# Kernel optimization log

Hardware: AMD Instinct MI355X
Metric: run time of the kernel (lower is better)

Reference implementation:

```python
import math
import jax, jax.numpy as jnp
from jax import lax
import numpy as np

D_MODEL = 1024
BATCH = 8
SEQ = 2048
DEPTH = 2
DEC_BATCH = 128
DEC_SEQ = 1
PAST_LEN = 16384

N_EVEN = (DEPTH + 1) // 2
N_ODD = DEPTH // 2
MH = 4
MLSTM_DIM = D_MODEL
MDK = MLSTM_DIM // MH
MDV = MLSTM_DIM // MH
GATE_CAP = 15.0
SSM_DIM = D_MODEL
SP = 64
SH = SSM_DIM // SP
SG = 2
SN = 128
CONV_W = 4
CONV_DIM = SSM_DIM + 2 * SG * SN
IN_DIM = 4 * MLSTM_DIM + 2 * MH + SSM_DIM + CONV_DIM + SH
MIX_DIM = MLSTM_DIM + SSM_DIM
POOL_WINDOWS = (2, 4, 8, 16)
POOL_GROUPS = 4
POOL_C = D_MODEL // POOL_GROUPS
POOL_BUF = max(POOL_WINDOWS) - 1
FF = -(-8 * D_MODEL // (3 * 256)) * 256
CHUNK = 64
EPS = 1e-6


F32 = jnp.float32


def _rmsnorm(x, g):
    xf = x.astype(F32)
    y = xf * lax.rsqrt(jnp.mean(xf * xf, axis=-1, keepdims=True) + EPS)
    return (y * g.astype(F32)).astype(x.dtype)


def _softcap(x):
    return GATE_CAP * jnp.tanh(x / GATE_CAP)


def _chunk_len(t):
    return CHUNK if t % CHUNK == 0 else t


def _mlstm(q, k, v, logi, logf, c0, n0, m0):
    B, T, H, DK = q.shape
    DV = v.shape[-1]
    L = _chunk_len(T)
    NC = T // L

    def blk(a):
        a = a.reshape((B, NC, L, H) + a.shape[3:])
        return a.transpose((1, 0, 3, 2) + tuple(range(4, a.ndim)))

    mask = jnp.tril(jnp.ones((L, L), bool))

    def step(carry, inp):
        c, n, m = carry
        qc, kc, vc, li, lf = inp
        b = jnp.cumsum(lf, axis=-1)
        dlog = jnp.where(mask, b[..., :, None] - b[..., None, :] + li[..., None, :], -jnp.inf)
        inter = b + m[..., None]
        mt = jnp.maximum(inter, jnp.max(dlog, axis=-1))
        s = jnp.einsum('bhtd,bhsd->bhts', qc, kc) * jnp.exp(dlog - mt[..., None])
        iw = jnp.exp(inter - mt)
        num = jnp.einsum('bhts,bhsv->bhtv', s, vc) + iw[..., None] * jnp.einsum('bhtd,bhdv->bhtv', qc, c)
        den = jnp.sum(s, axis=-1) + iw * jnp.einsum('bhtd,bhd->bht', qc, n)
        h = num / jnp.maximum(jnp.abs(den), jnp.exp(-mt))[..., None]
        bl = b[..., -1]
        g = bl[..., None] - b + li
        m_new = jnp.maximum(bl + m, jnp.max(g, axis=-1))
        w = jnp.exp(g - m_new[..., None])
        dec = jnp.exp(bl + m - m_new)
        c_new = dec[..., None, None] * c + jnp.einsum('bhs,bhsd,bhsv->bhdv', w, kc, vc)
        n_new = dec[..., None] * n + jnp.einsum('bhs,bhsd->bhd', w, kc)
        return (c_new, n_new, m_new), h

    xs = (blk(q.astype(F32)), blk(k.astype(F32)), blk(v.astype(F32)), blk(logi), blk(logf))
    (c, n, m), h = lax.scan(step, (c0.astype(F32), n0.astype(F32), m0.astype(F32)), xs)
    h = h.transpose(1, 0, 3, 2, 4).reshape(B, T, H, DV)
    return h, c, n, m


def _ssd(x, dt, a, bm, cm, h0):
    B, T, H, P = x.shape
    G, N = bm.shape[2], bm.shape[3]
    E = H // G
    L = _chunk_len(T)
    NC = T // L
    xb = x.astype(F32).reshape(B, NC, L, G, E, P).transpose(1, 0, 3, 4, 2, 5)
    dtb = dt.reshape(B, NC, L, G, E).transpose(1, 0, 3, 4, 2)
    ab = a.reshape(B, NC, L, G, E).transpose(1, 0, 3, 4, 2)
    bb = bm.astype(F32).reshape(B, NC, L, G, N).transpose(1, 0, 3, 2, 4)
    cb = cm.astype(F32).reshape(B, NC, L, G, N).transpose(1, 0, 3, 2, 4)
    mask = jnp.tril(jnp.ones((L, L), bool))

    def step(h, inp):
        xc, dtc, ac, bc, cc = inp
        cum = jnp.cumsum(ac, axis=-1)
        decay = jnp.exp(jnp.where(mask, cum[..., :, None] - cum[..., None, :], -jnp.inf))
        w = jnp.einsum('bgtn,bgsn->bgts', cc, bc)[:, :, None] * decay * dtc[..., None, :]
        y = jnp.einsum('bgets,bgesp->bgetp', w, xc) + jnp.exp(cum)[..., None] * jnp.einsum('bgtn,bgepn->bgetp', cc, h)
        wend = jnp.exp(cum[..., -1:] - cum) * dtc
        h_new = jnp.exp(cum[..., -1])[..., None, None] * h + jnp.einsum('bges,bgesp,bgsn->bgepn', wend, xc, bc)
        return h_new, y

    h, y = lax.scan(step, h0.astype(F32).reshape(B, G, E, P, N), (xb, dtb, ab, bb, cb))
    y = y.transpose(1, 0, 4, 2, 3, 5).reshape(B, T, H, P)
    return y, h.reshape(B, H, P, N)


def _causal_conv(xbc, buf, w, b):
    T = xbc.shape[1]
    ext = jnp.concatenate([buf.astype(xbc.dtype), xbc], axis=1)
    y = sum(ext[:, j:j + T] * w[j] for j in range(CONV_W)) + b
    return jax.nn.silu(y), ext[:, -(CONV_W - 1):]


def _mixer_ab(u, c0, n0, m0, h0, cbuf, w_in, b_ig, b_fg, g_mh, conv_w, conv_b, dt_bias, a_log, d_skip, g_ssm, w_out):
    B, T, _ = u.shape
    proj = jnp.einsum('btd,de->bte', u, w_in)
    sizes = (MLSTM_DIM, MLSTM_DIM, MLSTM_DIM, MLSTM_DIM, MH, MH, SSM_DIM, CONV_DIM, SH)
    q, k, v, o, ig, fg, z, xbc, dtr = jnp.split(proj, np.cumsum(sizes)[:-1].tolist(), axis=-1)
    logi = _softcap(ig.astype(F32) + b_ig.astype(F32))
    logf = jax.nn.log_sigmoid(_softcap(fg.astype(F32) + b_fg.astype(F32)))
    hq = q.reshape(B, T, MH, MDK) * (MDK ** -0.5)
    h, c, n, m = _mlstm(hq, k.reshape(B, T, MH, MDK), v.reshape(B, T, MH, MDV), logi, logf, c0, n0, m0)
    h = _rmsnorm(h.astype(u.dtype), g_mh.reshape(MH, MDV)).reshape(B, T, MLSTM_DIM) * jax.nn.sigmoid(o)
    xbc, cbuf_new = _causal_conv(xbc, cbuf, conv_w, conv_b)
    xs, bm, cm = jnp.split(xbc, [SSM_DIM, SSM_DIM + SG * SN], axis=-1)
    dt = jax.nn.softplus(dtr.astype(F32) + dt_bias.astype(F32))
    A = -jnp.exp(a_log.astype(F32))
    xh = xs.reshape(B, T, SH, SP)
    y, hs = _ssd(xh, dt, dt * A, bm.reshape(B, T, SG, SN), cm.reshape(B, T, SG, SN), h0)
    y = (y + d_skip.astype(F32)[:, None] * xh.astype(F32)).astype(u.dtype).reshape(B, T, SSM_DIM) * jax.nn.silu(z)
    y = _rmsnorm(y.reshape(B, T, SG, SSM_DIM // SG), g_ssm.reshape(SG, SSM_DIM // SG)).reshape(B, T, SSM_DIM)
    out = jnp.einsum('bte,ed->btd', jnp.concatenate([h, y], axis=-1), w_out)
    return out, c, n, m, hs, cbuf_new


def _mixer_pool(u, buf, start, w_pool, scale):
    B, T, D = u.shape
    ext = jnp.concatenate([buf.astype(u.dtype), u], axis=1)
    csum = lax.cumsum(ext.astype(F32), axis=1)
    csum = jnp.concatenate([jnp.zeros((B, 1, D), F32), csum], axis=1)
    hi = csum[:, POOL_BUF + 1:]
    pos = start + jnp.arange(T)
    parts = []
    for g, w in enumerate(POOL_WINDOWS):
        sl = slice(g * POOL_C, (g + 1) * POOL_C)
        lo = csum[:, POOL_BUF + 1 - w:POOL_BUF + 1 - w + T, sl]
        cnt = jnp.minimum(pos + 1, w).astype(F32)
        parts.append((hi[..., sl] - lo) / cnt[None, :, None])
    pooled = jnp.concatenate(parts, axis=-1)
    d = (pooled - u.astype(F32)).astype(u.dtype).reshape(B, T, POOL_GROUPS, POOL_C)
    out = jnp.einsum('btgc,gce->btge', d, w_pool).reshape(B, T, D) * scale
    return out, ext[:, -POOL_BUF:]


def _ffn(u, wg, wu, wd):
    return jnp.einsum('btf,fd->btd', jax.nn.silu(u @ wg) * (u @ wu), wd)


def _trunk(x, st_c, st_n, st_m, st_ssm, st_conv, st_pool, start, p):
    cs, ns, ms, hss, cvs, pls = [], [], [], [], [], []
    dt = x.dtype
    for l in range(DEPTH):
        u = _rmsnorm(x, p['g_mix_pre'][l])
        if l % 2 == 0:
            e = l // 2
            mix, c, n, m, hs, cb = _mixer_ab(u, st_c[e], st_n[e], st_m[e], st_ssm[e], st_conv[e],
                                             p['w_in_ab'][e], p['b_igate'][e], p['b_fgate'][e], p['g_mlstm'][e],
                                             p['conv_w'][e], p['conv_b'][e], p['dt_bias'][e], p['a_log'][e],
                                             p['d_skip'][e], p['g_ssm'][e], p['w_out_ab'][e])
            cs.append(c.astype(dt)); ns.append(n.astype(dt)); ms.append(m.astype(dt))
            hss.append(hs.astype(dt)); cvs.append(cb.astype(dt))
        else:
            o = l // 2
            mix, pb = _mixer_pool(u, st_pool[o], start, p['w_pool'][o], p['pool_scale'][o])
            pls.append(pb.astype(dt))
        x = x + _rmsnorm(mix, p['g_mix_post'][l])
        u = _rmsnorm(x, p['g_ffn_pre'][l])
        x = x + _rmsnorm(_ffn(u, p['w_gate'][l], p['w_up'][l], p['w_down'][l]), p['g_ffn_post'][l])
    return x, jnp.stack(cs), jnp.stack(ns), jnp.stack(ms), jnp.stack(hss), jnp.stack(cvs), jnp.stack(pls)


def setup_inputs(seed: int = 0) -> dict:
    key = jax.random.key(seed)
    ks = iter(jax.random.split(key, 32))

    def nrm(shape, s=1.0):
        return s * jax.random.normal(next(ks), shape, F32)

    x_prompt = nrm((BATCH, SEQ, D_MODEL))
    x_sample = nrm((DEC_BATCH, DEC_SEQ, D_MODEL))
    state_mlstm_c = nrm((N_EVEN, DEC_BATCH, MH, MDK, MDV), 0.1)
    state_mlstm_n = nrm((N_EVEN, DEC_BATCH, MH, MDK), 0.1)
    state_mlstm_m = nrm((N_EVEN, DEC_BATCH, MH))
    state_ssm = nrm((N_EVEN, DEC_BATCH, SH, SP, SN), 0.1)
    state_conv = nrm((N_EVEN, DEC_BATCH, CONV_W - 1, CONV_DIM))
    state_pool = nrm((N_ODD, DEC_BATCH, POOL_BUF, D_MODEL))
    g_mix_pre = 1.0 + nrm((DEPTH, D_MODEL), 0.05)
    g_mix_post = 1.0 + nrm((DEPTH, D_MODEL), 0.05)
    g_ffn_pre = 1.0 + nrm((DEPTH, D_MODEL), 0.05)
    g_ffn_post = 1.0 + nrm((DEPTH, D_MODEL), 0.05)
    w_in_ab = nrm((N_EVEN, D_MODEL, IN_DIM), D_MODEL ** -0.5)
    b_igate = nrm((N_EVEN, MH), 0.1)
    b_fgate = jnp.linspace(3.0, 6.0, MH, dtype=F32)[None, :] + nrm((N_EVEN, MH), 0.1)
    g_mlstm = 1.0 + nrm((N_EVEN, MLSTM_DIM), 0.05)
    conv_w = nrm((N_EVEN, CONV_W, CONV_DIM), CONV_W ** -0.5)
    conv_b = nrm((N_EVEN, CONV_DIM), 0.01)
    dt0 = jnp.exp(jax.random.uniform(next(ks), (N_EVEN, SH), F32, math.log(1e-3), math.log(1e-1)))
    dt_bias = dt0 + jnp.log(-jnp.expm1(-dt0))
    a_log = jnp.log(jax.random.uniform(next(ks), (N_EVEN, SH), F32, 1.0, 16.0))
    d_skip = 1.0 + nrm((N_EVEN, SH), 0.1)
    g_ssm = 1.0 + nrm((N_EVEN, SSM_DIM), 0.05)
    w_out_ab = nrm((N_EVEN, MIX_DIM, D_MODEL), MIX_DIM ** -0.5)
    w_pool = nrm((N_ODD, POOL_GROUPS, POOL_C, POOL_C), POOL_C ** -0.5)
    pool_scale = 1.0 + nrm((N_ODD, D_MODEL), 0.1)
    w_gate = nrm((DEPTH, D_MODEL, FF), D_MODEL ** -0.5)
# ... rest of the reference not shown
```

## Files before the change

kernel.hip:

```cpp
#include <hip/hip_runtime.h>
#include <cstdio>
#include <cstring>
#include <cstdint>
namespace pg8 {
#define PG8_LAS __attribute__((address_space(3)))
typedef unsigned short bf16_t;
typedef short bf16x8 __attribute__((ext_vector_type(8)));
typedef float f32x4 __attribute__((ext_vector_type(4)));
typedef float f32x2 __attribute__((ext_vector_type(2)));
typedef unsigned u32x4 __attribute__((ext_vector_type(4)));
constexpr int BM = 256, BK = 64, HALF = 128, HTB = HALF * BK * 2  , STAGE_BYTES = 8 * HTB, NXCD = 8, WGM = 8;

__host__ __device__ __forceinline__ int lds_byte(int r, int c) { const int st = (r >> 4) * 2 + (c >> 5), rr = r & 15, cc = c & 31, ob = rr * 64 + cc * 2; return st * 1024 + (ob ^ (((ob >> 9) & 1) << 5)); }
__host__ __device__ __forceinline__ void stage_rc(int b, int& R, int& C) { const int st = b / 1024, sb = b % 1024, swz = sb ^ (((sb >> 9) & 1) << 5); R = (st >> 1) * 16 + swz / 64; C = (st & 1) * 32 + (swz % 64) / 2; }
__host__ __device__ __forceinline__ int perm32(int rho) { const int n = rho >> 4, i = rho & 15; return 8 * (i >> 2) + 4 * n + (i & 3); }

struct Unit { int pm, pn; };
struct Gemm { const bf16_t* A; const bf16_t* Bt; int M, N, K, lda, ldb, a_pn_off; };

struct StaticOrder {
    int nM, nN, nwg, G, c;
    __host__ __device__ void init(int M, int N, int G_, int c_) { nM = M / BM; nN = N / BM; nwg = nM * nN; G = G_; c = c_; }
    __host__ __device__ bool next(int i, Unit& u) const {
        const long L = (long)i * G + c; if (L >= nwg) return false;
        int wgid = (int)L; { const int q = nwg / NXCD, r = nwg % NXCD, xcd = wgid % NXCD, off = wgid / NXCD; wgid = (xcd < r ? xcd * (q + 1) : r * (q + 1) + (xcd - r) * q) + off; }
        const int nig = WGM * nN, gid = wgid / nig, fm = gid * WGM, gsz = (nM - fm) < WGM ? (nM - fm) : WGM;
        u.pm = fm + ((wgid % nig) % gsz); u.pn = (wgid % nig) / gsz; return true;
    }
    __device__ __forceinline__ void a_ready(const Unit&) const {}
    __device__ __forceinline__ void done(const Unit&) const {}
};

__device__ __forceinline__ unsigned cvt_pk_bf16(float lo, float hi) { unsigned r; asm volatile("v_cvt_pk_bf16_f32 %0, %1, %2" : "=v"(r) : "v"(lo), "v"(hi)); return r; }

struct EpiF32 {
    static constexpr bool PERM = false, AFTER_DRAIN = false;
    float* C; int ldc, pad;
    __device__ __forceinline__ void operator()(const f32x4 (&acc)[2][2][4][2], const Unit& u, int wr, int wc, int fr, int fq) const {
        const int row0 = u.pm * BM + wr * 64 + fr, col0 = u.pn * BM + wc * 32 + 4 * fq;
#pragma unroll
        for (int ai = 0; ai < 2; ++ai)
#pragma unroll
            for (int m = 0; m < 4; ++m) { float* rowp = C + (size_t)(row0 + ai * HALF + m * 16) * ldc + col0;
#pragma unroll
                for (int bj = 0; bj < 2; ++bj)
#pragma unroll
                    for (int n = 0; n < 2; ++n) *(f32x4*)(rowp + bj * HALF + n * 16) = acc[ai][bj][m][n]; }
    }
};
struct EpiBf16 {
    static constexpr bool PERM = true, AFTER_DRAIN = false;
    bf16_t* O; int ldc, pad;
    __device__ __forceinline__ void operator()(const f32x4 (&acc)[2][2][4][2], const Unit& u, int wr, int wc, int fr, int fq) const {
        const int row0 = u.pm * BM + wr * 64 + fr; const int col0 = u.pn * BM + wc * 32 + 8 * fq;
#pragma unroll
        for (int ai = 0; ai < 2; ++ai)
#pragma unroll
            for (int m = 0; m < 4; ++m) { bf16_t* rowp = O + (size_t)(row0 + ai * HALF + m * 16) * ldc + col0;
#pragma unroll
                for (int bj = 0; bj < 2; ++bj) { const f32x4 v0 = acc[ai][bj][m][0], v1 = acc[ai][bj][m][1];
                    u32x4 w; w.x = cvt_pk_bf16(v0[0], v0[1]); w.y = cvt_pk_bf16(v0[2], v0[3]); w.z = cvt_pk_bf16(v1[0], v1[1]); w.w = cvt_pk_bf16(v1[2], v1[3]);
                    *(u32x4*)(rowp + bj * HALF) = w; } }
    }
};
__device__ __forceinline__ float silu_f(float x) { return x * __builtin_amdgcn_rcpf(1.0f + __expf(-x)); }
struct EpiSwiGLU {
    static constexpr bool PERM = true, AFTER_DRAIN = false;
    bf16_t* O; int ldc, pad;
    __device__ __forceinline__ void operator()(const f32x4 (&acc)[2][2][4][2], const Unit& u, int wr, int wc, int fr, int fq) const {
        const int row0 = u.pm * BM + wr * 64 + fr; const int col0 = u.pn * HALF + wc * 32 + 8 * fq;
// ... 1 lines not shown
        for (int ai = 0; ai < 2; ++ai)
#pragma unroll
            for (int m = 0; m < 4; ++m) { bf16_t* rowp = O + (size_t)(row0 + ai * HALF + m * 16) * ldc + col0;
                const f32x4 g0 = acc[ai][0][m][0], g1 = acc[ai][0][m][1], u0 = acc[ai][1][m][0], u1 = acc[ai][1][m][1];
                float h[8];
#pragma unroll
                for (int j = 0; j < 4; ++j) { h[j] = silu_f(g0[j]) * u0[j]; h[4 + j] = silu_f(g1[j]) * u1[j]; }
                u32x4 w; w.x = cvt_pk_bf16(h[0], h[1]); w.y = cvt_pk_bf16(h[2], h[3]); w.z = cvt_pk_bf16(h[4], h[5]); w.w = cvt_pk_bf16(h[6], h[7]);
                *(u32x4*)rowp = w; }
    }
};

template <class Epi, class Sched, bool ALIGN_EPI = false, bool SP2 = false>
__device__ __forceinline__ void gemm_phase(PG8_LAS unsigned char* lds, const Gemm g, const Sched& S, const Epi& E) {
    const int tid = threadIdx.x, wid = __builtin_amdgcn_readfirstlane(tid >> 6), lane = tid & 63, wr = wid >> 2, wc = wid & 3, fr = lane & 15, fq = lane >> 4;
    const int K = g.K, nt = K / BK;
    unsigned voffA[2], voffB[2];
#pragma unroll
    for (int i = 0; i < 2; ++i) { int R, C; stage_rc(tid * 16 + i * 8192, R, C); const int Rb = Epi::PERM ? ((R & ~31) + perm32(R & 31)) : R;
        voffA[i] = (unsigned)(R * g.lda + C) * 2u; voffB[i] = (unsigned)(Rb * g.ldb + C) * 2u; }
    const size_t kstep = (size_t)(BK * 2);
    const size_t hstepA = (size_t)HALF * g.lda * 2, hstepB = (size_t)HALF * g.ldb * 2;
    const size_t tstepA = 2 * hstepA, tstepB = 2 * hstepB;
    const size_t pnoffA = (size_t)g.a_pn_off * 2;
    const unsigned ldsw = (unsigned)wid * 1024u;
    const int aoff = lds_byte(wr * 64 + fr, fq * 8), boff = lds_byte(wc * 32 + fr, fq * 8);
#define PG8_SA(b, h) (((b) * 2 + (h)) * HTB)
#define PG8_SB(b, h) ((4 + (b) * 2 + (h)) * HTB)
#define PG8_STAGE(bufoff, gbase, voff) do { _Pragma("unroll") for (int _i = 0; _i < 2; ++_i) \
        __builtin_amdgcn_global_load_lds((const unsigned*)((const char*)(gbase) + (voff)[_i]), (PG8_LAS unsigned*)(lds + (bufoff) + ldsw + _i * 8192), 16, 0, 0); } while (0)
#define PG8_LDA(dst, b, h) do { _Pragma("unroll") for (int m = 0; m < 4; ++m) _Pragma("unroll") for (int k = 0; k < 2; ++k) dst[m][k] = *(const PG8_LAS bf16x8*)(lds + PG8_SA(b, h) + aoff + m * 2048 + k * 1024); } while (0)
#define PG8_LDB(dst, b, h) do { _Pragma("unroll") for (int n = 0; n < 2; ++n) _Pragma("unroll") for (int k = 0; k < 2; ++k) dst[n][k] = *(const PG8_LAS bf16x8*)(lds + PG8_SB(b, h) + boff + n * 2048 + k * 1024); } while (0)
#define PG8_MMA(ai, bj, At, Bt) do { __builtin_amdgcn_s_setprio(1); _Pragma("unroll") for (int m = 0; m < 4; ++m) _Pragma("unroll") for (int n = 0; n < 2; ++n) _Pragma("unroll") for (int k = 0; k < 2; ++k) \
        acc[ai][bj][m][n] = __builtin_amdgcn_mfma_f32_16x16x32_bf16(Bt[n][k], At[m][k], acc[ai][bj][m][n], 0, 0, 0); __builtin_amdgcn_s_setprio(0); } while (0)
#define PG8_WAIT_V(n) asm volatile("s_waitcnt vmcnt(" #n ")" ::: "memory")
#define PG8_WAIT_L(n) asm volatile("s_waitcnt lgkmcnt(" #n ")" ::: "memory")
#define PG8_BAR __builtin_amdgcn_s_barrier()
#define PG8_SCHED __builtin_amdgcn_sched_barrier(0)
    Unit cur, nxt; int ui = 0;
    if (!S.next(0, cur)) return;
    f32x4 acc[2][2][4][2];
#pragma unroll
    for (int a = 0; a < 2; ++a)
#pragma unroll
        for (int b = 0; b < 2; ++b)
#pragma unroll
            for (int m = 0; m < 4; ++m)
#pragma unroll
                for (int n = 0; n < 2; ++n) acc[a][b][m][n] = (f32x4){0.f, 0.f, 0.f, 0.f};
    bf16x8 At[4][2], B0[2][2], B1[2][2];
    const char* cA = (const char*)g.A + (size_t)cur.pm * tstepA + (size_t)cur.pn * pnoffA; const char* cB = (const char*)g.Bt + (size_t)cur.pn * tstepB;
    S.a_ready(cur);
    if constexpr (SP2) {
        PG8_STAGE(PG8_SB(0, 0), cB, voffB); PG8_STAGE(PG8_SB(0, 1), cB + hstepB, voffB); PG8_STAGE(PG8_SA(0, 0), cA, voffA); PG8_STAGE(PG8_SA(0, 1), cA + hstepA, voffA);
        if (wr == 1) PG8_BAR;
        PG8_WAIT_V(2); PG8_BAR;
        PG8_STAGE(PG8_SB(1, 0), cB + kstep, voffB); PG8_STAGE(PG8_SA(1, 0), cA + kstep, voffA); PG8_STAGE(PG8_SB(1, 1), cB + hstepB + kstep, voffB);
        PG8_WAIT_V(6); PG8_BAR;
    } else {
        PG8_STAGE(PG8_SB(0, 0), cB, voffB); PG8_STAGE(PG8_SA(0, 0), cA, voffA); PG8_STAGE(PG8_SB(0, 1), cB + hstepB, voffB); PG8_STAGE(PG8_SA(0, 1), cA + hstepA, voffA);
        if (wr == 1) PG8_BAR;
        PG8_WAIT_V(4); PG8_BAR;
        PG8_STAGE(PG8_SB(1, 0), cB + kstep, voffB); PG8_STAGE(PG8_SA(1, 0), cA + kstep, voffA); PG8_STAGE(PG8_SB(1, 1), cB + hstepB + kstep, voffB);
        PG8_WAIT_V(6); PG8_BAR;
    }
    for (;;) {
        const bool has_next = S.next(ui + 1, nxt);
        const char* nA = has_next ? (const char*)g.A + (size_t)nxt.pm * tstepA + (size_t)nxt.pn * pnoffA : cA; const char* nB = has_next ? (const char*)g.Bt + (size_t)nxt.pn * tstepB : cB;
        for (int t = 0; t < nt; t += 2) {
            const bool last = (t == nt - 2);
            const char* a1 = cA + (size_t)(t + 1) * kstep;
            const char* a2 = last ? nA : cA + (size_t)(t + 2) * kstep; const char* b2 = last ? nB : cB + (size_t)(t + 2) * kstep;
            const char* a3 = a2 + kstep; const char* b3 = b2 + kstep;
            if (last && has_next) S.a_ready(nxt);
            if constexpr (SP2) {
            PG8_LDB(B0, 0, 0); PG8_LDB(B1, 0, 1); PG8_SCHED; PG8_LDA(At, 0, 0); PG8_STAGE(PG8_SA(1, 1), a1 + hstepA, voffA);
            PG8_WAIT_V(8); PG8_WAIT_L(0); PG8_BAR; PG8_MMA(0, 0, At, B0); PG8_MMA(0, 1, At, B1); PG8_BAR; PG8_SCHED;
            PG8_LDA(At, 0, 1); PG8_STAGE(PG8_SB(0, 0), b2, voffB); PG8_STAGE(PG8_SB(0, 1), b2 + hstepB, voffB); PG8_STAGE(PG8_SA(0, 0), a2, voffA);
            PG8_WAIT_V(8); PG8_WAIT_L(0); PG8_BAR; PG8_MMA(1, 0, At, B0); PG8_MMA(1, 1, At, B1); PG8_BAR; PG8_SCHED;
            PG8_LDB(B0, 1, 0); PG8_LDB(B1, 1, 1); PG8_SCHED; PG8_LDA(At, 1, 0); PG8_STAGE(PG8_SA(0, 1), a2 + hstepA, voffA);
            PG8_WAIT_V(8); PG8_WAIT_L(0); PG8_BAR; PG8_MMA(0, 0, At, B0); PG8_MMA(0, 1, At, B1); PG8_BAR; PG8_SCHED;
            PG8_LDA(At, 1, 1); PG8_STAGE(PG8_SB(1, 0), b3, voffB); PG8_STAGE(PG8_SB(1, 1), b3 + hstepB, voffB); PG8_STAGE(PG8_SA(1, 0), a3, voffA);
            PG8_WAIT_V(8); PG8_WAIT_L(0); PG8_BAR; PG8_MMA(1, 0, At, B0); PG8_MMA(1, 1, At, B1); PG8_BAR; PG8_SCHED;
            } else {
            PG8_LDB(B0, 0, 0); PG8_SCHED; PG8_LDA(At, 0, 0); PG8_STAGE(PG8_SA(1, 1), a1 + hstepA, voffA);
            PG8_WAIT_L(8); PG8_BAR; PG8_WAIT_L(0); PG8_MMA(0, 0, At, B0); PG8_BAR; PG8_SCHED;
            PG8_LDB(B1, 0, 1); PG8_STAGE(PG8_SB(0, 0), b2, voffB);
            PG8_BAR; PG8_WAIT_L(0); PG8_MMA(0, 1, At, B1); PG8_BAR;
            PG8_LDA(At, 0, 1); PG8_STAGE(PG8_SA(0, 0), a2, voffA);
            PG8_BAR; PG8_WAIT_L(0); PG8_MMA(1, 0, At, B0); PG8_BAR; PG8_SCHED;
            PG8_STAGE(PG8_SB(0, 1), b2 + hstepB, voffB);
// ... 54 lines not shown
constexpr size_t O_NP = O_CS + (size_t)MS * MH * MDK * MDV;
constexpr size_t O_NS = O_NP + (size_t)BATCH * MH * MDK;
constexpr size_t O_MP = O_NS + (size_t)MS * MH * MDK;
constexpr size_t O_MS = O_MP + (size_t)BATCH * MH;
constexpr size_t O_SSP = O_MS + (size_t)MS * MH;
constexpr size_t O_SSS = O_SSP + (size_t)BATCH * SH * SP * SN;
constexpr size_t O_CVP = O_SSS + (size_t)MS * SH * SP * SN;
constexpr size_t O_CVS = O_CVP + (size_t)BATCH * 3 * CONVD;
constexpr size_t O_PLP = O_CVS + (size_t)MS * 3 * CONVD;
constexpr size_t O_PLS = O_PLP + (size_t)BATCH * 15 * D;
constexpr size_t O_END = O_PLS + (size_t)MS * 15 * D;
static_assert(O_END == 73241120, "output size");
constexpr size_t al(size_t x) { return (x + 4095) & ~(size_t)4095; }
constexpr size_t WS_CTL = 0, CTL_BYTES = 1u << 20;
constexpr size_t WS_WIN = WS_CTL + CTL_BYTES;
constexpr size_t WS_WOUT = WS_WIN + al((size_t)NIN * D * 2);
constexpr size_t WS_WGU = WS_WOUT + al((size_t)D * MIX * 2);
constexpr size_t WS_WDN = WS_WGU + 2 * al((size_t)NGU * D * 2);
constexpr size_t WS_WPOOL = WS_WDN + 2 * al((size_t)D * FF * 2);
constexpr size_t WS_U = WS_WPOOL + al((size_t)D * 256 * 2);
constexpr size_t WS_G = WS_U + al((size_t)MPAD * D * 2);
constexpr size_t WS_XC = WS_G + al((size_t)MR * GW * 4);
constexpr size_t WS_HY = WS_XC + al((size_t)MR * CONVD * 2);
constexpr size_t WS_PROJ = WS_HY + al((size_t)MPAD * MIX * 2);
constexpr size_t WS_OUTF = WS_PROJ;
constexpr size_t WS_HMID = WS_OUTF + al((size_t)MPAD * D * 4);
constexpr size_t WS_U2F = WS_HMID + al((size_t)MPAD * FF * 2);
constexpr size_t WS_END0 = WS_PROJ + al((size_t)MPAD * NIN * 2);
constexpr size_t WS_END1 = WS_U2F + al((size_t)MR * D * 4);
constexpr size_t WS_END = WS_END0 > WS_END1 ? WS_END0 : WS_END1;
}

typedef unsigned short bf16;
#define LAS __attribute__((address_space(3)))
typedef float f32x4 __attribute__((ext_vector_type(4)));
typedef unsigned u32x4 __attribute__((ext_vector_type(4)));
typedef unsigned u32x2 __attribute__((ext_vector_type(2)));

__device__ __forceinline__ unsigned f2bf(float f) { unsigned u = __builtin_bit_cast(unsigned, f); return (u + 0x7fffu + ((u >> 16) & 1u)) >> 16; }
__device__ __forceinline__ unsigned pk2(float lo, float hi) { return f2bf(lo) | (f2bf(hi) << 16); }
__device__ __forceinline__ float bf2f(unsigned short b) { return __builtin_bit_cast(float, (unsigned)b << 16); }
__device__ __forceinline__ float bflo(unsigned w) { return __builtin_bit_cast(float, w << 16); }
__device__ __forceinline__ float bfhi(unsigned w) { return __builtin_bit_cast(float, w & 0xffff0000u); }
__device__ __forceinline__ f32x4 ld_bf4(const bf16* p) { const u32x2 w = *(const u32x2*)p; return (f32x4){bflo(w.x), bfhi(w.x), bflo(w.y), bfhi(w.y)}; }
__device__ __forceinline__ void st_bf4(bf16* p, f32x4 v) { u32x2 w; w.x = pk2(v.x, v.y); w.y = pk2(v.z, v.w); *(u32x2*)p = w; }
__device__ __forceinline__ float wave_sum(float v) {
#pragma unroll
// ... 128 lines not shown
}

__device__ __forceinline__ const float* x_row(const float* xp, const float* xs, int r) { return r < MP ? xp + (size_t)r * D : xs + (size_t)(r - MP) * D; }

__device__ __forceinline__ void norm0_phase(const float* xp, const float* xs, const float* g, bf16* U, int gw, int ngw, int lane) {
    for (int r = gw; r < MPAD; r += ngw) {
        bf16* o = U + (size_t)r * D;
        if (r >= MR) {
#pragma unroll
            for (int j = 0; j < 4; ++j) *(u32x2*)(o + 4 * lane + 256 * j) = (u32x2){0u, 0u};
            continue; }
        const float* x = x_row(xp, xs, r);
        f32x4 v[4]; float ss = 0.f;
#pragma unroll
        for (int j = 0; j < 4; ++j) { v[j] = *(const f32x4*)(x + 4 * lane + 256 * j); ss += v[j].x * v[j].x + v[j].y * v[j].y + v[j].z * v[j].z + v[j].w * v[j].w; }
        const float rstd = 1.0f / sqrtf(wave_sum(ss) * (1.0f / D) + EPS);
#pragma unroll
        for (int j = 0; j < 4; ++j) { const f32x4 gg = *(const f32x4*)(g + 4 * lane + 256 * j); st_bf4(o + 4 * lane + 256 * j, v[j] * rstd * gg); }
    }
}

__device__ __forceinline__ void conv_phase(const bf16* proj, const float* sconv, const float* cw, const float* cb, const float* big, const float* bfg,
                                           const float* dtb, const float* alog, bf16* XC, float* G, float* out, size_t t0, size_t nthr) {
    for (size_t i = t0; i < (size_t)MR * (CONVD / 4); i += nthr) {
        const int r = (int)(i / (CONVD / 4)), c = 4 * (int)(i % (CONVD / 4));
        f32x4 acc = *(const f32x4*)(cb + c);
#pragma unroll
        for (int j = 0; j < 4; ++j) {
            f32x4 xv;
            if (r < MP) { const int t = r & (SEQ - 1); if (t - 3 + j < 0) continue; xv = ld_bf4(proj + (size_t)(r - 3 + j) * NIN + PX + c); }
            else { const int b = r - MP; if (j < 3) xv = *(const f32x4*)(sconv + ((size_t)b * 3 + j) * CONVD + c); else xv = ld_bf4(proj + (size_t)r * NIN + PX + c); }
            acc += xv * *(const f32x4*)(cw + (size_t)j * CONVD + c);
        }
        f32x4 y; y.x = silu_x(acc.x); y.y = silu_x(acc.y); y.z = silu_x(acc.z); y.w = silu_x(acc.w);
        st_bf4(XC + (size_t)r * CONVD + c, y);
    }
    for (size_t i = t0; i < (size_t)BATCH * 3 * (CONVD / 4); i += nthr) {
        const int c = 4 * (int)(i % (CONVD / 4)), j = (int)(i / (CONVD / 4)) % 3, b = (int)(i / (CONVD / 4)) / 3;
        *(f32x4*)(out + O_CVP + ((size_t)b * 3 + j) * CONVD + c) = ld_bf4(proj + (size_t)(b * SEQ + SEQ - 3 + j) * NIN + PX + c);
    }
    for (size_t i = t0; i < (size_t)MS * 3 * (CONVD / 4); i += nthr) {
        const int c = 4 * (int)(i % (CONVD / 4)), j = (int)(i / (CONVD / 4)) % 3, b = (int)(i / (CONVD / 4)) / 3;
        f32x4 v; if (j < 2) v = *(const f32x4*)(sconv + ((size_t)b * 3 + j + 1) * CONVD + c); else v = ld_bf4(proj + (size_t)(MP + b) * NIN + PX + c);
        *(f32x4*)(out + O_CVS + ((size_t)b * 3 + j) * CONVD + c) = v;
    }
    for (size_t i = t0; i < (size_t)MR * 24; i += nthr) {
        const int r = (int)(i / 24), k = (int)(i % 24);
        const float pre = bf2f(proj[(size_t)r * NIN + PG + k]);
        float* g = G + (size_t)r * GW;
        if (k < 4) g[k] = softcap_f(pre + big[k]);
        else if (k < 8) { const float x = softcap_f(pre + bfg[k - 4]); g[k] = fminf(x, 0.f) - log1pf(expf(-fabsf(x))); }
        else { const int hd = k - 8; const float dt = softplus_f(pre + dtb[hd]); g[8 + hd] = dt; g[24 + hd] = -dt * expf(alog[hd]); }
    }
}

constexpr int MLN_LDS_F = 4096 + 4096 + 512 + 4096 + 64 + 80 + 16;
__device__ __forceinline__ void mlstm_prompt_naive(const bf16* proj, const float* G, bf16* HY, float* out, int item, LAS float* L, int tid  ) {
    const int vs = item & 7, h = (item >> 3) & 3, b = item >> 5;
// ... 146 lines not shown
        for (int j = 0; j < 8; ++j) {
            v[j] = ld_bf4(hy + 4 * lane + 256 * j);
            if (j >= 4) { const f32x4 z = ld_bf4(pr + PZ + 4 * lane + 256 * (j - 4)); v[j].x *= silu_x(z.x); v[j].y *= silu_x(z.y); v[j].z *= silu_x(z.z); v[j].w *= silu_x(z.w); }
            ss[j] = wave_sum(v[j].x * v[j].x + v[j].y * v[j].y + v[j].z * v[j].z + v[j].w * v[j].w);
        }
#pragma unroll
        for (int j = 0; j < 8; ++j) {
            const int col = 4 * lane + 256 * j;
            f32x4 o;
            if (j < 4) {
                const float rstd = 1.0f / sqrtf(ss[j] * (1.0f / 256.0f) + EPS);
                const f32x4 gg = *(const f32x4*)(gml + col), og = ld_bf4(pr + PO + col);
                o = v[j] * rstd * gg; o.x *= sigmoid_f(og.x); o.y *= sigmoid_f(og.y); o.z *= sigmoid_f(og.z); o.w *= sigmoid_f(og.w);
            } else {
                const int j0 = 4 + ((j - 4) & ~1);
                const float rstd = 1.0f / sqrtf((ss[j0] + ss[j0 + 1]) * (1.0f / 512.0f) + EPS);
                o = v[j] * rstd * *(const f32x4*)(gssm + col - 1024);
            }
            st_bf4(hy + col, o);
        }
    }
}

__device__ __forceinline__ void rowpass_phase(const float* xp, const float* xs, const float* xin, const float* outf, const float* gpost, const float* gnext,
                                              float* xout, bf16* UB, float* UF, int gw, int ngw, int lane) {
    for (int r = gw; r < MPAD; r += ngw) {
        if (r >= MR) {
            if (UB) {
#pragma unroll
                for (int j = 0; j < 4; ++j) *(u32x2*)(UB + (size_t)r * D + 4 * lane + 256 * j) = (u32x2){0u, 0u}; }
            continue; }
        const float* xi = xin ? xin + (size_t)r * D : x_row(xp, xs, r);
        f32x4 o[4], x[4]; float ss = 0.f;
#pragma unroll
        for (int j = 0; j < 4; ++j) { o[j] = *(const f32x4*)(outf + (size_t)r * D + 4 * lane + 256 * j); x[j] = *(const f32x4*)(xi + 4 * lane + 256 * j);
            ss += o[j].x * o[j].x + o[j].y * o[j].y + o[j].z * o[j].z + o[j].w * o[j].w; }
        const float rstd = 1.0f / sqrtf(wave_sum(ss) * (1.0f / D) + EPS);
        float ss2 = 0.f;
#pragma unroll
        for (int j = 0; j < 4; ++j) { x[j] += o[j] * rstd * *(const f32x4*)(gpost + 4 * lane + 256 * j); *(f32x4*)(xout + (size_t)r * D + 4 * lane + 256 * j) = x[j];
            ss2 += x[j].x * x[j].x + x[j].y * x[j].y + x[j].z * x[j].z + x[j].w * x[j].w; }
        if (gnext) {
            const float rstd2 = 1.0f / sqrtf(wave_sum(ss2) * (1.0f / D) + EPS);
#pragma unroll
            for (int j = 0; j < 4; ++j) { const f32x4 u = x[j] * rstd2 * *(const f32x4*)(gnext + 4 * lane + 256 * j);
                if (UB) st_bf4(UB + (size_t)r * D + 4 * lane + 256 * j, u);
                if (UF) *(f32x4*)(UF + (size_t)r * D + 4 * lane + 256 * j) = u; }
        }
    }
}

__device__ __forceinline__ void pool_phase(const float* U2F, const float* spool, bf16* DP, float* out, size_t t0, size_t nthr) {
    for (size_t i = t0; i < (size_t)MPAD * (D / 4); i += nthr) {
        const int r = (int)(i / (D / 4)), c = 4 * (int)(i % (D / 4));
        if (r >= MR) { *(u32x2*)(DP + (size_t)r * D + c) = (u32x2){0u, 0u}; continue; }
        const int w = 2 << (c >> 8);
        const f32x4 u = *(const f32x4*)(U2F + (size_t)r * D + c);
        f32x4 s = u; float cnt;
        if (r < MP) { const int t = r & (SEQ - 1); const int n = (t + 1 < w) ? t + 1 : w; cnt = (float)n;
            for (int k = 1; k < n; ++k) s += *(const f32x4*)(U2F + (size_t)(r - k) * D + c); }
        else { const int b = r - MP; cnt = (float)w;
            for (int k = 1; k < w; ++k) s += *(const f32x4*)(spool + ((size_t)b * 15 + 15 - k) * D + c); }
        st_bf4(DP + (size_t)r * D + c, s / cnt - u);
    }
    for (size_t i = t0; i < (size_t)BATCH * 15 * (D / 4); i += nthr) {
        const int c = 4 * (int)(i % (D / 4)), j = (int)(i / (D / 4)) % 15, b = (int)(i / (D / 4)) / 15;
        *(f32x4*)(out + O_PLP + ((size_t)b * 15 + j) * D + c) = *(const f32x4*)(U2F + (size_t)(b * SEQ + SEQ - 15 + j) * D + c);
    }
    for (size_t i = t0; i < (size_t)MS * 15 * (D / 4); i += nthr) {
        const int c = 4 * (int)(i % (D / 4)), j = (int)(i / (D / 4)) % 15, b = (int)(i / (D / 4)) / 15;
        f32x4 v; if (j < 14) v = *(const f32x4*)(spool + ((size_t)b * 15 + j + 1) * D + c); else v = *(const f32x4*)(U2F + (size_t)(MP + b) * D + c);
        *(f32x4*)(out + O_PLS + ((size_t)b * 15 + j) * D + c) = v;
    }
}
typedef short bf16x8 __attribute__((ext_vector_type(8)));
typedef short s16x4 __attribute__((ext_vector_type(4)));
typedef short v4i16_t __attribute__((ext_vector_type(4)));
__device__ __forceinline__ bf16x8 rowfrag(const LAS unsigned char* img, int ld, int row0, int k0, int fr, int fq) {
    return *(const LAS bf16x8*)(img + (row0 + fr) * ld + (k0 + 8 * fq) * 2);
}
__device__ __forceinline__ s16x4 vtr(const LAS unsigned char* p) { return __builtin_bit_cast(s16x4, __builtin_amdgcn_ds_read_tr16_b64_v4i16((LAS v4i16_t*)p)); }
__device__ __forceinline__ bf16x8 trfrag(const LAS unsigned char* img, int ld, int k0, int m0, int fr, int fq) {
    const LAS unsigned char* a = img + (k0 + 8 * fq + (fr >> 2)) * ld + (m0 + 4 * (fr & 3)) * 2;
    const s16x4 lo = vtr(a), hi = vtr(a + 4 * ld);
    return (bf16x8){lo[0], lo[1], lo[2], lo[3], hi[0], hi[1], hi[2], hi[3]};
// ... 262 lines not shown
#pragma unroll
    for (int p = 0; p < 4; ++p)
#pragma unroll
        for (int jj = 0; jj < 4; ++jj) out[O_SSP + ((size_t)(b * SH + head) * SP + 16 * p + fr) * SN + 16 * w + 4 * fq + jj] = acc[p][jj];
}
struct Args { const float* in[N_IN]; float* out; unsigned char* ws; };
__global__ void __launch_bounds__(NTHREADS, 2) mega_fwd(Args args) {
    extern __shared__ __attribute__((aligned(16))) unsigned char lds_raw[];
    LAS unsigned char* lds = (LAS unsigned char*)lds_raw;
    const int tid = threadIdx.x, lane = tid & 63, wave = __builtin_amdgcn_readfirstlane(tid >> 6);
    const int G = gridDim.x, bx = blockIdx.x;
    const int vcu = (G % 8 == 0) ? (bx % 8) * (G / 8) + bx / 8 : bx;
    const int gw = vcu * NWAVES + wave, ngw = G * NWAVES;
    const size_t gt = (size_t)vcu * NTHREADS + tid, ngt = (size_t)G * NTHREADS;
    unsigned char* ws = args.ws; float* out = args.out;
    const float* const* in = args.in;
    gu32* ctl = (gu32*)(ws + WS_CTL);
    for (int u = tid; u < (LDS_BYTES - LDSCTL_OFF) / 4; u += NTHREADS) ((LAS unsigned*)(lds + LDSCTL_OFF))[u] = 0u;
    __syncthreads();
    volatile LAS unsigned* MISC = (volatile LAS unsigned*)(lds + MISC_OFF);
    XcdBarrier bar = xcd_barrier_post((unsigned*)(ctl + CW_BAR), MISC + 8);
    bf16* WIN = (bf16*)(ws + WS_WIN); bf16* WOUT = (bf16*)(ws + WS_WOUT); bf16* WPOOL = (bf16*)(ws + WS_WPOOL);
    bf16* U = (bf16*)(ws + WS_U); float* Gt = (float*)(ws + WS_G); bf16* XC = (bf16*)(ws + WS_XC); bf16* HY = (bf16*)(ws + WS_HY);
    bf16* PROJ = (bf16*)(ws + WS_PROJ); float* OUTF = (float*)(ws + WS_OUTF); bf16* HMID = (bf16*)(ws + WS_HMID); float* U2F = (float*)(ws + WS_U2F);
    float* Y = out + O_Y;
#define GEMM_PHASE(EPI, gA, gB, gN, gK, glda, gldb, gpn, epi) do { pg8::Gemm g_{gA, gB, MPAD, gN, gK, glda, gldb, gpn}; pg8::StaticOrder S_; S_.init(MPAD, gN, G, bx); \
        pg8::gemm_phase<EPI, pg8::StaticOrder, true, true>(lds + RING_OFF, g_, S_, epi); } while (0)

    prep_phase(in, ws, (LAS float*)(lds + RING_OFF + wave * 16384), gw, ngw, lane);
    norm0_phase(in[I_XP], in[I_XS], in[I_GMIXPRE], U, gw, ngw, lane);
    xcd_barrier(bar);
    GEMM_PHASE(pg8::EpiBf16, U, WIN, NIN, D, D, D, 0, (pg8::EpiBf16{PROJ, NIN, 0}));
    xcd_barrier(bar);
    conv_phase(PROJ, in[I_SCONV], in[I_CONVW], in[I_CONVB], in[I_BIG], in[I_BFG], in[I_DTBIAS], in[I_ALOG], XC, Gt, out, gt, ngt);
    xcd_barrier(bar);
    {
        static_assert(ms::END <= RING_BYTES && ss::END <= RING_BYTES, "scan LDS maps");
        if (vcu < 128) mlstm_scan_mfma(PROJ, Gt, HY, out, vcu, lds + RING_OFF, tid);
        else ssd_scan_mfma(XC, Gt, in[I_DSKIP], HY, out, vcu - 128, lds + RING_OFF, tid);
        __syncthreads();
        const int half = tid >> 8, ht = tid & 255;
        const int hb = vcu * 2 + half, nhb = G * 2;
        for (int it = hb; it < MS * MH; it += nhb) mlstm_sample_item(PROJ, Gt, in[I_SC], in[I_SN], in[I_SM], HY, out, it, (LAS float*)(lds + RING_OFF) + half * 2048, ht);
        for (int it = hb; it < MS * SH; it += nhb) ssd_sample_item(XC, Gt, in[I_DSKIP], in[I_SSSM], HY, out, it, ht);
    }
    xcd_barrier(bar);
    finish_phase(PROJ, in[I_GMLSTM], in[I_GSSM], HY, gw, ngw, lane);
    xcd_barrier(bar);
    GEMM_PHASE(pg8::EpiF32, HY, WOUT, D, MIX, MIX, MIX, 0, (pg8::EpiF32{OUTF, D, 0}));
    xcd_barrier(bar);
    rowpass_phase(in[I_XP], in[I_XS], nullptr, OUTF, in[I_GMIXPOST], in[I_GFFNPRE], Y, U, nullptr, gw, ngw, lane);
    xcd_barrier(bar);
    GEMM_PHASE(pg8::EpiSwiGLU, U, (bf16*)(ws + WS_WGU), NGU, D, D, D, 0, (pg8::EpiSwiGLU{HMID, FF, 0}));
    xcd_barrier(bar);
    GEMM_PHASE(pg8::EpiF32, HMID, (bf16*)(ws + WS_WDN), D, FF, FF, FF, 0, (pg8::EpiF32{OUTF, D, 0}));
    xcd_barrier(bar);
    rowpass_phase(in[I_XP], in[I_XS], Y, OUTF, in[I_GFFNPOST], in[I_GMIXPRE] + D, Y, nullptr, U2F, gw, ngw, lane);
    xcd_barrier(bar);
    pool_phase(U2F, in[I_SPOOL], U, out, gt, ngt);
    xcd_barrier(bar);
    GEMM_PHASE(pg8::EpiF32, U, WPOOL, D, 256, D, 256, 256, (pg8::EpiF32{OUTF, D, 0}));
    xcd_barrier(bar);
    rowpass_phase(in[I_XP], in[I_XS], Y, OUTF, in[I_GMIXPOST] + D, in[I_GFFNPRE] + D, Y, U, nullptr, gw, ngw, lane);
    xcd_barrier(bar);
    GEMM_PHASE(pg8::EpiSwiGLU, U, (bf16*)(ws + WS_WGU + al((size_t)NGU * D * 2)), NGU, D, D, D, 0, (pg8::EpiSwiGLU{HMID, FF, 0}));
    xcd_barrier(bar);
    GEMM_PHASE(pg8::EpiF32, HMID, (bf16*)(ws + WS_WDN + al((size_t)D * FF * 2)), D, FF, FF, FF, 0, (pg8::EpiF32{OUTF, D, 0}));
    xcd_barrier(bar);
    rowpass_phase(in[I_XP], in[I_XS], Y, OUTF, in[I_GFFNPOST] + D, nullptr, Y, nullptr, nullptr, gw, ngw, lane);
#undef GEMM_PHASE
}

extern "C" void kernel_launch(void* const* d_in, const int* in_sizes, int n_in, void* d_out, int out_size, void* d_ws, size_t ws_size, hipStream_t stream) {
    static int grid = 0;
    if (grid == 0) {
        if (n_in != N_IN || (size_t)out_size != O_END || ws_size < WS_END) {
            fprintf(stderr, "kernel_launch: unexpected sizes n_in %d out %d ws %zu (need %zu)\n", n_in, out_size, ws_size, (size_t)WS_END); grid = -1; return; }
        int dev = 0, cus = 0, per_cu = 0;
        if (hipGetDevice(&dev) != hipSuccess || hipDeviceGetAttribute(&cus, hipDeviceAttributeMultiprocessorCount, dev) != hipSuccess) { grid = -1; return; }
        if (hipFuncSetAttribute((const void*)mega_fwd, hipFuncAttributeMaxDynamicSharedMemorySize, LDS_BYTES) != hipSuccess) { fprintf(stderr, "kernel_launch: hipFuncSetAttribute failed\n"); grid = -1; return; }
        if (hipOccupancyMaxActiveBlocksPerMultiprocessor(&per_cu, (const void*)mega_fwd, NTHREADS, LDS_BYTES) != hipSuccess || per_cu < 1) {
            fprintf(stderr, "kernel_launch: occupancy query says %d blocks per CU; need 1\n", per_cu); grid = -1; (void)hipGetLastError(); return; }
        grid = cus;
        if (grid != 256) fprintf(stderr, "kernel_launch: note: %d CUs (tuned for 256)\n", grid);
    }
    if (grid < 0) return;
    (void)hipMemsetAsync((char*)d_ws + cfg::WS_CTL, 0, CTL_ZERO_BYTES, stream);
    Args a; memset(&a, 0, sizeof(a));
    for (int i = 0; i < N_IN; ++i) a.in[i] = (const float*)d_in[i];
    a.out = (float*)d_out; a.ws = (unsigned char*)d_ws;
    void* kargs[] = {&a};
    hipError_t e = hipLaunchCooperativeKernel((const void*)mega_fwd, dim3(grid), dim3(NTHREADS), kargs, LDS_BYTES, stream);
// ... 3 lines not shown
```

Baseline: 1.850 ms.

## Split-K the decode-row tile of N=D GEMMs into slabs and register-tile conv

For the GEMMs with output width D (out-projection, FFN down, pool projection), the prompt rows run as before. The last 256-row tile, which holds the 128 decode rows plus padding, is now split along K into 256-wide slices written to an f32 slab buffer, and the rowpass phase sums those slices. Without the split, these GEMMs have only a few tiles, so the decode tile would leave CUs idle. The change also rewrites the prompt conv as 16-row register-tiled sliding windows to cut redundant loads, and fully unrolls the pooling window loops. The cost is extra slab traffic and reduction work in rowpass, plus the decode-tile rows computed only at half height (acc[0] only).

```diff
diff --git a/kernel.hip b/kernel.hip
--- a/kernel.hip
+++ b/kernel.hip
@@ -15,8 +15,8 @@
 __host__ __device__ __forceinline__ void stage_rc(int b, int& R, int& C) { const int st = b / 1024, sb = b % 1024, swz = sb ^ (((sb >> 9) & 1) << 5); R = (st >> 1) * 16 + swz / 64; C = (st & 1) * 32 + (swz % 64) / 2; }
 __host__ __device__ __forceinline__ int perm32(int rho) { const int n = rho >> 4, i = rho & 15; return 8 * (i >> 2) + 4 * n + (i & 3); }
 
-struct Unit { int pm, pn; };
-struct Gemm { const bf16_t* A; const bf16_t* Bt; int M, N, K, lda, ldb, a_pn_off; };
+struct Unit { int pm, pn, ks; };
+struct Gemm { const bf16_t* A; const bf16_t* Bt; int M, N, K, lda, ldb, a_pn_off, ksl, pad; };
 
 struct StaticOrder {
     int nM, nN, nwg, G, c;
@@ -25,8 +25,15 @@
         const long L = (long)i * G + c; if (L >= nwg) return false;
         int wgid = (int)L; { const int q = nwg / NXCD, r = nwg % NXCD, xcd = wgid % NXCD, off = wgid / NXCD; wgid = (xcd < r ? xcd * (q + 1) : r * (q + 1) + (xcd - r) * q) + off; }
         const int nig = WGM * nN, gid = wgid / nig, fm = gid * WGM, gsz = (nM - fm) < WGM ? (nM - fm) : WGM;
-        u.pm = fm + ((wgid % nig) % gsz); u.pn = (wgid % nig) / gsz; return true;
-    }
+        u.pm = fm + ((wgid % nig) % gsz); u.pn = (wgid % nig) / gsz; u.ks = 0; return true;
+    }
+    __device__ __forceinline__ void a_ready(const Unit&) const {}
+    __device__ __forceinline__ void done(const Unit&) const {}
+};
+
+struct SliceOrder {
+    int nN, nks, G, c, pm;
+    __device__ __forceinline__ bool next(int i, Unit& u) const { const int L = i * G + c; if (L >= nN * nks) return false; u.pm = pm; u.pn = L % nN; u.ks = L / nN; return true; }
     __device__ __forceinline__ void a_ready(const Unit&) const {}
     __device__ __forceinline__ void done(const Unit&) const {}
 };
@@ -46,6 +53,19 @@
                 for (int bj = 0; bj < 2; ++bj)
 #pragma unroll
                     for (int n = 0; n < 2; ++n) *(f32x4*)(rowp + bj * HALF + n * 16) = acc[ai][bj][m][n]; }
+    }
+};
+struct EpiSlab {
+    static constexpr bool PERM = false, AFTER_DRAIN = false;
+    float* S; int ldc, pad;
+    __device__ __forceinline__ void operator()(const f32x4 (&acc)[2][2][4][2], const Unit& u, int wr, int wc, int fr, int fq) const {
+        const int row0 = wr * 64 + fr, col0 = u.pn * BM + wc * 32 + 4 * fq;
+#pragma unroll
+        for (int m = 0; m < 4; ++m) { float* rowp = S + ((size_t)u.ks * HALF + row0 + m * 16) * ldc + col0;
+#pragma unroll
+            for (int bj = 0; bj < 2; ++bj)
+#pragma unroll
+                for (int n = 0; n < 2; ++n) *(f32x4*)(rowp + bj * HALF + n * 16) = acc[0][bj][m][n]; }
     }
 };
 struct EpiBf16 {
@@ -93,7 +113,7 @@
     const size_t kstep = (size_t)(BK * 2);
     const size_t hstepA = (size_t)HALF * g.lda * 2, hstepB = (size_t)HALF * g.ldb * 2;
     const size_t tstepA = 2 * hstepA, tstepB = 2 * hstepB;
-    const size_t pnoffA = (size_t)g.a_pn_off * 2;
+    const size_t pnoffA = (size_t)g.a_pn_off * 2, ksoff = (size_t)g.ksl * 2;
     const unsigned ldsw = (unsigned)wid * 1024u;
     const int aoff = lds_byte(wr * 64 + fr, fq * 8), boff = lds_byte(wc * 32 + fr, fq * 8);
 #define PG8_SA(b, h) (((b) * 2 + (h)) * HTB)
@@ -120,7 +140,7 @@
 #pragma unroll
                 for (int n = 0; n < 2; ++n) acc[a][b][m][n] = (f32x4){0.f, 0.f, 0.f, 0.f};
     bf16x8 At[4][2], B0[2][2], B1[2][2];
-    const char* cA = (const char*)g.A + (size_t)cur.pm * tstepA + (size_t)cur.pn * pnoffA; const char* cB = (const char*)g.Bt + (size_t)cur.pn * tstepB;
+    const char* cA = (const char*)g.A + (size_t)cur.pm * tstepA + (size_t)cur.pn * pnoffA + (size_t)cur.ks * ksoff; const char* cB = (const char*)g.Bt + (size_t)cur.pn * tstepB + (size_t)cur.ks * ksoff;
     S.a_ready(cur);
     if constexpr (SP2) {
         PG8_STAGE(PG8_SB(0, 0), cB, voffB); PG8_STAGE(PG8_SB(0, 1), cB + hstepB, voffB); PG8_STAGE(PG8_SA(0, 0), cA, voffA); PG8_STAGE(PG8_SA(0, 1), cA + hstepA, voffA);
@@ -137,7 +157,7 @@
     }
     for (;;) {
         const bool has_next = S.next(ui + 1, nxt);
-        const char* nA = has_next ? (const char*)g.A + (size_t)nxt.pm * tstepA + (size_t)nxt.pn * pnoffA : cA; const char* nB = has_next ? (const char*)g.Bt + (size_t)nxt.pn * tstepB : cB;
+        const char* nA = has_next ? (const char*)g.A + (size_t)nxt.pm * tstepA + (size_t)nxt.pn * pnoffA + (size_t)nxt.ks * ksoff : cA; const char* nB = has_next ? (const char*)g.Bt + (size_t)nxt.pn * tstepB + (size_t)nxt.ks * ksoff : cB;
         for (int t = 0; t < nt; t += 2) {
             const bool last = (t == nt - 2);
             const char* a1 = cA + (size_t)(t + 1) * kstep;
@@ -238,7 +258,8 @@
 constexpr size_t WS_G = WS_U + al((size_t)MPAD * D * 2);
 constexpr size_t WS_XC = WS_G + al((size_t)MR * GW * 4);
 constexpr size_t WS_HY = WS_XC + al((size_t)MR * CONVD * 2);
-constexpr size_t WS_PROJ = WS_HY + al((size_t)MPAD * MIX * 2);
+constexpr size_t WS_SLAB = WS_HY + al((size_t)MPAD * MIX * 2);
+constexpr size_t WS_PROJ = WS_SLAB + al((size_t)11 * 128 * D * 4);
 constexpr size_t WS_OUTF = WS_PROJ;
 constexpr size_t WS_HMID = WS_OUTF + al((size_t)MPAD * D * 4);
 constexpr size_t WS_U2F = WS_HMID + al((size_t)MPAD * FF * 2);
@@ -413,18 +434,27 @@
 
 __device__ __forceinline__ void conv_phase(const bf16* proj, const float* sconv, const float* cw, const float* cb, const float* big, const float* bfg,
                                            const float* dtb, const float* alog, bf16* XC, float* G, float* out, size_t t0, size_t nthr) {
-    for (size_t i = t0; i < (size_t)MR * (CONVD / 4); i += nthr) {
-        const int r = (int)(i / (CONVD / 4)), c = 4 * (int)(i % (CONVD / 4));
+    for (size_t i = t0; i < (size_t)(MP / 16) * (CONVD / 4); i += nthr) {
+        const int c = 4 * (int)(i % (CONVD / 4)), r0 = 16 * (int)(i / (CONVD / 4)), tq = r0 & (SEQ - 1);
+        f32x4 xv[19];
+#pragma unroll
+        for (int k = 0; k < 19; ++k) { if (k >= 3 || tq > 0) xv[k] = ld_bf4(proj + (size_t)(r0 - 3 + k) * NIN + PX + c); else xv[k] = (f32x4){0.f, 0.f, 0.f, 0.f}; }
+        const f32x4 w0 = *(const f32x4*)(cw + c), w1 = *(const f32x4*)(cw + CONVD + c), w2 = *(const f32x4*)(cw + 2 * CONVD + c), w3 = *(const f32x4*)(cw + 3 * CONVD + c), bb = *(const f32x4*)(cb + c);
+#pragma unroll
+        for (int k = 0; k < 16; ++k) {
+            const f32x4 acc = bb + xv[k] * w0 + xv[k + 1] * w1 + xv[k + 2] * w2 + xv[k + 3] * w3;
+            f32x4 y; y.x = silu_x(acc.x); y.y = silu_x(acc.y); y.z = silu_x(acc.z); y.w = silu_x(acc.w);
+            st_bf4(XC + (size_t)(r0 + k) * CONVD + c, y);
+        }
+    }
+    for (size_t i = t0; i < (size_t)MS * (CONVD / 4); i += nthr) {
+        const int b = (int)(i / (CONVD / 4)), c = 4 * (int)(i % (CONVD / 4)); const size_t r = (size_t)MP + b;
         f32x4 acc = *(const f32x4*)(cb + c);
 #pragma unroll
-        for (int j = 0; j < 4; ++j) {
-            f32x4 xv;
-            if (r < MP) { const int t = r & (SEQ - 1); if (t - 3 + j < 0) continue; xv = ld_bf4(proj + (size_t)(r - 3 + j) * NIN + PX + c); }
-            else { const int b = r - MP; if (j < 3) xv = *(const f32x4*)(sconv + ((size_t)b * 3 + j) * CONVD + c); else xv = ld_bf4(proj + (size_t)r * NIN + PX + c); }
-            acc += xv * *(const f32x4*)(cw + (size_t)j * CONVD + c);
-        }
+        for (int j = 0; j < 3; ++j) acc += *(const f32x4*)(sconv + ((size_t)b * 3 + j) * CONVD + c) * *(const f32x4*)(cw + (size_t)j * CONVD + c);
+        acc += ld_bf4(proj + r * NIN + PX + c) * *(const f32x4*)(cw + (size_t)3 * CONVD + c);
         f32x4 y; y.x = silu_x(acc.x); y.y = silu_x(acc.y); y.z = silu_x(acc.z); y.w = silu_x(acc.w);
-        st_bf4(XC + (size_t)r * CONVD + c, y);
+        st_bf4(XC + r * CONVD + c, y);
     }
     for (size_t i = t0; i < (size_t)BATCH * 3 * (CONVD / 4); i += nthr) {
         const int c = 4 * (int)(i % (CONVD / 4)), j = (int)(i / (CONVD / 4)) % 3, b = (int)(i / (CONVD / 4)) / 3;
@@ -617,7 +647,7 @@
     }
 }
 
-__device__ __forceinline__ void rowpass_phase(const float* xp, const float* xs, const float* xin, const float* outf, const float* gpost, const float* gnext,
+__device__ __forceinline__ void rowpass_phase(const float* xp, const float* xs, const float* xin, const float* outf, const float* slab, int nks, const float* gpost, const float* gnext,
                                               float* xout, bf16* UB, float* UF, int gw, int ngw, int lane) {
     for (int r = gw; r < MPAD; r += ngw) {
         if (r >= MR) {
@@ -628,7 +658,9 @@
         const float* xi = xin ? xin + (size_t)r * D : x_row(xp, xs, r);
         f32x4 o[4], x[4]; float ss = 0.f;
 #pragma unroll
-        for (int j = 0; j < 4; ++j) { o[j] = *(const f32x4*)(outf + (size_t)r * D + 4 * lane + 256 * j); x[j] = *(const f32x4*)(xi + 4 * lane + 256 * j);
+        for (int j = 0; j < 4; ++j) { x[j] = *(const f32x4*)(xi + 4 * lane + 256 * j);
+            if (r < MP) o[j] = *(const f32x4*)(outf + (size_t)r * D + 4 * lane + 256 * j);
+            else { o[j] = (f32x4){0.f, 0.f, 0.f, 0.f}; for (int ks = 0; ks < nks; ++ks) o[j] += *(const f32x4*)(slab + ((size_t)ks * 128 + (r - MP)) * D + 4 * lane + 256 * j); }
             ss += o[j].x * o[j].x + o[j].y * o[j].y + o[j].z * o[j].z + o[j].w * o[j].w; }
         const float rstd = 1.0f / sqrtf(wave_sum(ss) * (1.0f / D) + EPS);
         float ss2 = 0.f;
@@ -653,9 +685,11 @@
         const f32x4 u = *(const f32x4*)(U2F + (size_t)r * D + c);
         f32x4 s = u; float cnt;
         if (r < MP) { const int t = r & (SEQ - 1); const int n = (t + 1 < w) ? t + 1 : w; cnt = (float)n;
-            for (int k = 1; k < n; ++k) s += *(const f32x4*)(U2F + (size_t)(r - k) * D + c); }
+#pragma unroll
+            for (int k = 1; k < 16; ++k) if (k < n) s += *(const f32x4*)(U2F + (size_t)(r - k) * D + c); }
         else { const int b = r - MP; cnt = (float)w;
-            for (int k = 1; k < w; ++k) s += *(const f32x4*)(spool + ((size_t)b * 15 + 15 - k) * D + c); }
+#pragma unroll
+            for (int k = 1; k < 16; ++k) if (k < w) s += *(const f32x4*)(spool + ((size_t)b * 15 + 15 - k) * D + c); }
         st_bf4(DP + (size_t)r * D + c, s / cnt - u);
     }
     for (size_t i = t0; i < (size_t)BATCH * 15 * (D / 4); i += nthr) {
@@ -964,10 +998,15 @@
     XcdBarrier bar = xcd_barrier_post((unsigned*)(ctl + CW_BAR), MISC + 8);
     bf16* WIN = (bf16*)(ws + WS_WIN); bf16* WOUT = (bf16*)(ws + WS_WOUT); bf16* WPOOL = (bf16*)(ws + WS_WPOOL);
     bf16* U = (bf16*)(ws + WS_U); float* Gt = (float*)(ws + WS_G); bf16* XC = (bf16*)(ws + WS_XC); bf16* HY = (bf16*)(ws + WS_HY);
-    bf16* PROJ = (bf16*)(ws + WS_PROJ); float* OUTF = (float*)(ws + WS_OUTF); bf16* HMID = (bf16*)(ws + WS_HMID); float* U2F = (float*)(ws + WS_U2F);
+    bf16* PROJ = (bf16*)(ws + WS_PROJ); float* OUTF = (float*)(ws + WS_OUTF); bf16* HMID = (bf16*)(ws + WS_HMID); float* U2F = (float*)(ws + WS_U2F); float* SLAB = (float*)(ws + WS_SLAB);
     float* Y = out + O_Y;
-#define GEMM_PHASE(EPI, gA, gB, gN, gK, glda, gldb, gpn, epi) do { pg8::Gemm g_{gA, gB, MPAD, gN, gK, glda, gldb, gpn}; pg8::StaticOrder S_; S_.init(MPAD, gN, G, bx); \
+#define GEMM_PHASE(EPI, gA, gB, gN, gK, glda, gldb, gpn, epi) do { pg8::Gemm g_{gA, gB, MPAD, gN, gK, glda, gldb, gpn, 0, 0}; pg8::StaticOrder S_; S_.init(MPAD, gN, G, bx); \
         pg8::gemm_phase<EPI, pg8::StaticOrder, true, true>(lds + RING_OFF, g_, S_, epi); } while (0)
+#define GEMM_PHASE_N1K(gA, gB, gK, glda, gldb, gpn, gnks, gksl) do { \
+        { pg8::Gemm g_{gA, gB, MP, D, gK, glda, gldb, gpn, 0, 0}; pg8::StaticOrder S_; S_.init(MP, D, G, bx); \
+          pg8::gemm_phase<pg8::EpiF32, pg8::StaticOrder, true, true>(lds + RING_OFF, g_, S_, (pg8::EpiF32{OUTF, D, 0})); } \
+        { pg8::Gemm g_{gA, gB, MPAD, D, 256, glda, gldb, gpn, gksl, 0}; pg8::SliceOrder S_{4, gnks, G, bx, MP / 256}; \
+          pg8::gemm_phase<pg8::EpiSlab, pg8::SliceOrder, true, true>(lds + RING_OFF, g_, S_, (pg8::EpiSlab{SLAB, D, 0})); } } while (0)
 
     prep_phase(in, ws, (LAS float*)(lds + RING_OFF + wave * 16384), gw, ngw, lane);
     norm0_phase(in[I_XP], in[I_XS], in[I_GMIXPRE], U, gw, ngw, lane);
@@ -989,27 +1028,27 @@
     xcd_barrier(bar);
     finish_phase(PROJ, in[I_GMLSTM], in[I_GSSM], HY, gw, ngw, lane);
     xcd_barrier(bar);
-    GEMM_PHASE(pg8::EpiF32, HY, WOUT, D, MIX, MIX, MIX, 0, (pg8::EpiF32{OUTF, D, 0}));
-    xcd_barrier(bar);
-    rowpass_phase(in[I_XP], in[I_XS], nullptr, OUTF, in[I_GMIXPOST], in[I_GFFNPRE], Y, U, nullptr, gw, ngw, lane);
+    GEMM_PHASE_N1K(HY, WOUT, MIX, MIX, MIX, 0, 8, 256);
+    xcd_barrier(bar);
+    rowpass_phase(in[I_XP], in[I_XS], nullptr, OUTF, SLAB, 8, in[I_GMIXPOST], in[I_GFFNPRE], Y, U, nullptr, gw, ngw, lane);
     xcd_barrier(bar);
     GEMM_PHASE(pg8::EpiSwiGLU, U, (bf16*)(ws + WS_WGU), NGU, D, D, D, 0, (pg8::EpiSwiGLU{HMID, FF, 0}));
     xcd_barrier(bar);
-    GEMM_PHASE(pg8::EpiF32, HMID, (bf16*)(ws + WS_WDN), D, FF, FF, FF, 0, (pg8::EpiF32{OUTF, D, 0}));
-    xcd_barrier(bar);
-    rowpass_phase(in[I_XP], in[I_XS], Y, OUTF, in[I_GFFNPOST], in[I_GMIXPRE] + D, Y, nullptr, U2F, gw, ngw, lane);
+    GEMM_PHASE_N1K(HMID, (bf16*)(ws + WS_WDN), FF, FF, FF, 0, 11, 256);
+    xcd_barrier(bar);
+    rowpass_phase(in[I_XP], in[I_XS], Y, OUTF, SLAB, 11, in[I_GFFNPOST], in[I_GMIXPRE] + D, Y, nullptr, U2F, gw, ngw, lane);
     xcd_barrier(bar);
     pool_phase(U2F, in[I_SPOOL], U, out, gt, ngt);
     xcd_barrier(bar);
-    GEMM_PHASE(pg8::EpiF32, U, WPOOL, D, 256, D, 256, 256, (pg8::EpiF32{OUTF, D, 0}));
-    xcd_barrier(bar);
-    rowpass_phase(in[I_XP], in[I_XS], Y, OUTF, in[I_GMIXPOST] + D, in[I_GFFNPRE] + D, Y, U, nullptr, gw, ngw, lane);
+    GEMM_PHASE_N1K(U, WPOOL, 256, D, 256, 256, 1, 0);
+    xcd_barrier(bar);
+    rowpass_phase(in[I_XP], in[I_XS], Y, OUTF, SLAB, 1, in[I_GMIXPOST] + D, in[I_GFFNPRE] + D, Y, U, nullptr, gw, ngw, lane);
     xcd_barrier(bar);
     GEMM_PHASE(pg8::EpiSwiGLU, U, (bf16*)(ws + WS_WGU + al((size_t)NGU * D * 2)), NGU, D, D, D, 0, (pg8::EpiSwiGLU{HMID, FF, 0}));
     xcd_barrier(bar);
-    GEMM_PHASE(pg8::EpiF32, HMID, (bf16*)(ws + WS_WDN + al((size_t)D * FF * 2)), D, FF, FF, FF, 0, (pg8::EpiF32{OUTF, D, 0}));
-    xcd_barrier(bar);
-    rowpass_phase(in[I_XP], in[I_XS], Y, OUTF, in[I_GFFNPOST] + D, nullptr, Y, nullptr, nullptr, gw, ngw, lane);
+    GEMM_PHASE_N1K(HMID, (bf16*)(ws + WS_WDN + al((size_t)D * FF * 2)), FF, FF, FF, 0, 11, 256);
+    xcd_barrier(bar);
+    rowpass_phase(in[I_XP], in[I_XS], Y, OUTF, SLAB, 11, in[I_GFFNPOST] + D, nullptr, Y, nullptr, nullptr, gw, ngw, lane);
 #undef GEMM_PHASE
 }
 
```

Measured after the change: 1.707 ms. -7.7%, faster.
